# Kernel tuning notes

Measured on AMD Instinct MI355X. Metric: run time of the kernel, lower is better.

## Reference

```python
"""Hybrid parallel-branch backbone for a flow-matching generator over latent tokens.

Inputs:
  x     (BATCH, SEQ, D_MODEL)      noisy latent tokens (flattened grid, row = t // GRID_W, col = t % GRID_W)
  c     (BATCH, D_MODEL)           per-sample conditioning vector (timestep + pooled condition)
  ctx   (BATCH, CTX_LEN, D_MODEL)  context tokens, an un-noised prefix passing through the same layers
  c_ctx (D_MODEL,)                 learned constant modulation vector for the context tokens
  per-layer weights stacked along a leading DEPTH axis
Output:
  (BATCH, SEQ, D_MODEL) latent stream after DEPTH layers.

Each layer: adaLN modulation -> one combined input projection -> two parallel token mixers
(A: GQA with per-head q/k RMSNorm and 2-D axial rotary, latent queries read [ctx keys ; latent keys]
in one softmax; B: multi-scale centred pooling mixer) each multiplied by its own SiLU gate path,
projected to D_MODEL, merged by per-channel sigmoid gates, one output projection, then
DeepNorm post-LayerNorm residual x <- LN(alpha * x + gate * y).
"""
import jax, jax.numpy as jnp
from jax import lax

D_MODEL = 1024
BATCH = 2
SEQ = 16384
DEPTH = 4

GRID_W = 64
CTX_LEN = 256
HEAD_DIM = 128
N_Q_HEADS = D_MODEL // HEAD_DIM
N_KV_HEADS = 2
GROUP = N_Q_HEADS // N_KV_HEADS
ATTN_WIDTH = N_Q_HEADS * HEAD_DIM
KV_WIDTH = N_KV_HEADS * HEAD_DIM
POOL_WIDTH = D_MODEL // 2
POOL_WINDOWS = (2, 4, 8, 16)
N_POOL_GROUPS = 4
POOL_GROUP = POOL_WIDTH // N_POOL_GROUPS
N_IN = 2 * ATTN_WIDTH + 2 * KV_WIDTH + 2 * POOL_WIDTH + 2 * D_MODEL
Q_BLOCK = 128
ROPE_THETA = 10000.0
ROT_AXIS = HEAD_DIM // 2
N_FREQ = ROT_AXIS // 2
EPS = 1e-6
ALPHA = (2 * DEPTH) ** 0.25
BETA = (8 * DEPTH) ** -0.25


def rms_norm(x, g):
    xf = x.astype(jnp.float32)
    y = xf * lax.rsqrt(jnp.mean(xf * xf, axis=-1, keepdims=True) + EPS)
    return (y * g.astype(jnp.float32)).astype(x.dtype)


def layer_norm(x, g, b):
    xf = x.astype(jnp.float32)
    mu = jnp.mean(xf, axis=-1, keepdims=True)
    var = jnp.mean(jnp.square(xf - mu), axis=-1, keepdims=True)
    y = (xf - mu) * lax.rsqrt(var + EPS)
    return (y * g.astype(jnp.float32) + b.astype(jnp.float32)).astype(x.dtype)


def rope_tables(L):
    t = jnp.arange(L, dtype=jnp.int32)
    row = (t // GRID_W).astype(jnp.float32)
    col = (t % GRID_W).astype(jnp.float32)
    inv_freq = 1.0 / (ROPE_THETA ** (jnp.arange(N_FREQ, dtype=jnp.float32) / N_FREQ))
    ang = jnp.stack([row[:, None] * inv_freq[None, :], col[:, None] * inv_freq[None, :]], axis=1)
    return jnp.cos(ang), jnp.sin(ang)


def apply_rope(x, cos, sin):
    xf = x.astype(jnp.float32).reshape(x.shape[:-1] + (2, 2, N_FREQ))
    x1 = xf[..., 0, :]
    x2 = xf[..., 1, :]
    out = jnp.stack([x1 * cos - x2 * sin, x1 * sin + x2 * cos], axis=-2)
    return out.reshape(x.shape).astype(x.dtype)


def split_in(h):
    sizes = (ATTN_WIDTH, KV_WIDTH, KV_WIDTH, ATTN_WIDTH, POOL_WIDTH, POOL_WIDTH, D_MODEL, D_MODEL)
    outs = []
    o = 0
    for s in sizes:
        outs.append(h[..., o:o + s])
        o += s
    return outs


def heads(q, k, v, q_g, k_g):
    B, L = q.shape[0], q.shape[1]
    q = rms_norm(q.reshape(B, L, N_KV_HEADS, GROUP, HEAD_DIM), q_g).transpose(0, 2, 3, 1, 4)
    k = rms_norm(k.reshape(B, L, N_KV_HEADS, HEAD_DIM), k_g).transpose(0, 2, 1, 3)
    v = v.reshape(B, L, N_KV_HEADS, HEAD_DIM).transpose(0, 2, 1, 3)
    return q, k, v


def attend(q, k, v):
    s = jnp.einsum('bgrqd,bgkd->bgrqk', q * (HEAD_DIM ** -0.5), k).astype(jnp.float32)
    p = jax.nn.softmax(s, axis=-1).astype(v.dtype)
    return jnp.einsum('bgrqk,bgkd->bgrqd', p, v)


def latent_attention(q, k_all, v_all):
    B, G, R, L, hd = q.shape
    nb = L // Q_BLOCK
    qb = q.reshape(B, G, R, nb, Q_BLOCK, hd).transpose(3, 0, 1, 2, 4, 5)
    ob = lax.map(lambda qblk: attend(qblk, k_all, v_all), qb)
    return ob.transpose(1, 0, 4, 2, 3, 5).reshape(B, L, G * R * hd)


def context_attention(q, k, v):
    B, G, R, T, hd = q.shape
    return attend(q, k, v).transpose(0, 3, 1, 2, 4).reshape(B, T, G * R * hd)


def window_mean(x, w):
    B, L, C = x.shape
    a = w // 2
    b = w - a
    xf = x.astype(jnp.float32)
    xp = jnp.pad(xf, ((0, 0), (a, b), (0, 0)))
    cs = jnp.concatenate([jnp.zeros((B, 1, C), jnp.float32), jnp.cumsum(xp, axis=1)], axis=1)
    s = cs[:, w:w + L] - cs[:, :L]
    t = jnp.arange(L, dtype=jnp.int32)
    cnt = (jnp.minimum(t + b, L) - jnp.maximum(t - a, 0)).astype(jnp.float32)
    return (s / cnt[None, :, None]).astype(x.dtype)


def pool_mixer(xb, w_pool, pool_scale):
    B, L, _ = xb.shape
    parts = []
    for gi, w in enumerate(POOL_WINDOWS):
        xg = xb[..., gi * POOL_GROUP:(gi + 1) * POOL_GROUP]
        parts.append(window_mean(xg, w) - xg)
    m = jnp.stack(parts, axis=2)
    y = jnp.einsum('blgc,gcd->blgd', m, w_pool).reshape(B, L, POOL_WIDTH)
    return y * pool_scale


def merge(o_attn, z_attn, p_pool, z_pool, g_attn, g_pool, w_br_a, w_br_b, w_out):
    ya = (o_attn * jax.nn.silu(z_attn)) @ w_br_a
    yb = (p_pool * jax.nn.silu(z_pool)) @ w_br_b
    y = jax.nn.sigmoid(g_attn) * ya + jax.nn.sigmoid(g_pool) * yb
    return y @ w_out


def layer(x, cx, c, c_ctx, cos, sin, w_mod, b_mod, w_in, q_g, k_g, w_pool, pool_scale,
          w_br_a, w_br_b, w_out, ln_g, ln_b, update_ctx):
    mod = jax.nn.silu(c) @ w_mod + b_mod
    mod_c = jax.nn.silu(c_ctx) @ w_mod + b_mod
    shift, scale, gate = mod[:, None, :D_MODEL], mod[:, None, D_MODEL:2 * D_MODEL], mod[:, None, 2 * D_MODEL:]
    shift_c, scale_c, gate_c = mod_c[:D_MODEL], mod_c[D_MODEL:2 * D_MODEL], mod_c[2 * D_MODEL:]
    u = x * (1.0 + scale) + shift
    uc = cx * (1.0 + scale_c) + shift_c

    q, k, v, za, xb, zb, ga, gb = split_in(u @ w_in)
    qc_, kc_, vc_, zac, xbc, zbc, gac, gbc = split_in(uc @ w_in)

    q, k, v = heads(q, k, v, q_g, k_g)
    q = apply_rope(q, cos, sin)
    k = apply_rope(k, cos, sin)
    qc, kc, vc = heads(qc_, kc_, vc_, q_g, k_g)

    k_all = jnp.concatenate([kc, k], axis=2)
    v_all = jnp.concatenate([vc, v], axis=2)
    o_lat = latent_attention(q, k_all, v_all)
    p_lat = pool_mixer(xb, w_pool, pool_scale)
    y_lat = merge(o_lat, za, p_lat, zb, ga, gb, w_br_a, w_br_b, w_out)
    x_new = layer_norm(ALPHA * x + gate * y_lat, ln_g, ln_b)

    if update_ctx:
        o_ctx = context_attention(qc, kc, vc)
        p_ctx = pool_mixer(xbc, w_pool, pool_scale)
        y_ctx = merge(o_ctx, zac, p_ctx, zbc, gac, gbc, w_br_a, w_br_b, w_out)
        cx = layer_norm(ALPHA * cx + gate_c * y_ctx, ln_g, ln_b)
    return x_new, cx


def setup_inputs(seed: int = 0) -> dict:
    key = jax.random.key(seed)
    ks = jax.random.split(key, 18)
    f32 = jnp.float32
    n = lambda k, s: jax.random.normal(k, s, f32)
    w_in = n(ks[6], (DEPTH, D_MODEL, N_IN)) * D_MODEL ** -0.5
    v_lo = ATTN_WIDTH + KV_WIDTH
    w_in = w_in.at[:, :, v_lo:v_lo + KV_WIDTH].multiply(BETA)
    return {
        "x": n(ks[0], (BATCH, SEQ, D_MODEL)),
        "c": n(ks[1], (BATCH, D_MODEL)),
        "ctx": n(ks[2], (BATCH, CTX_LEN, D_MODEL)),
        "c_ctx": n(ks[3], (D_MODEL,)),
        "w_mod": n(ks[4], (DEPTH, D_MODEL, 3 * D_MODEL)) * 0.5 * D_MODEL ** -0.5,
        "b_mod": n(ks[5], (DEPTH, 3 * D_MODEL)) * 0.01,
        "w_in": w_in,
        "q_norm": 1.0 + 0.02 * n(ks[7], (DEPTH, HEAD_DIM)),
        "k_norm": 1.0 + 0.02 * n(ks[8], (DEPTH, HEAD_DIM)),
        "w_pool": n(ks[9], (DEPTH, N_POOL_GROUPS, POOL_GROUP, POOL_GROUP)) * POOL_GROUP ** -0.5,
        "pool_scale": 1.0 + 0.1 * n(ks[10], (DEPTH, POOL_WIDTH)),
        "w_br_a": n(ks[11], (DEPTH, ATTN_WIDTH, D_MODEL)) * BETA * ATTN_WIDTH ** -0.5,
        "w_br_b": n(ks[12], (DEPTH, POOL_WIDTH, D_MODEL)) * BETA * POOL_WIDTH ** -0.5,
        "w_out": n(ks[13], (DEPTH, D_MODEL, D_MODEL)) * BETA * D_MODEL ** -0.5,
        "ln_g": 1.0 + 0.02 * n(ks[14], (DEPTH, D_MODEL)),
        "ln_b": 0.02 * n(ks[15], (DEPTH, D_MODEL)),
    }


def reference(x, c, ctx, c_ctx, w_mod, b_mod, w_in, q_norm, k_norm, w_pool, pool_scale,
              w_br_a, w_br_b, w_out, ln_g, ln_b):
    L = x.shape[1]
    cos, sin = rope_tables(L)
    cos = cos.astype(x.dtype)
    sin = sin.astype(x.dtype)
    cx = ctx
    for l in range(DEPTH):
        x, cx = layer(x, cx, c, c_ctx, cos, sin, w_mod[l], b_mod[l], w_in[l], q_norm[l], k_norm[l],
                      w_pool[l], pool_scale[l], w_br_a[l], w_br_b[l], w_out[l], ln_g[l], ln_b[l],
                      update_ctx=(l < DEPTH - 1))
    return x
```

## Files before the change

### kernel.hip

```cpp
#include <hip/hip_runtime.h>
#include <hip/hip_bf16.h>
#include <hip/hip_cooperative_groups.h>
#include <cstdio>
#include <cstdint>
namespace cg = cooperative_groups;

constexpr int DM = 1024, NBATCH = 2, SEQ = 16384, CTXL = 256, DEPTH = 4, HD = 128;
constexpr int TB = SEQ + CTXL;
constexpr int TROWS = NBATCH * TB;
constexpr int NIN = 5632;
constexpr float EPSV = 1e-6f;
constexpr float ALPHA_RES = 1.681792830507429f;
constexpr int NWAVES = 8, NTHREADS = 512;

constexpr size_t SZ_WIN = (size_t)NIN * DM * 2, SZ_WA = (size_t)DM * DM * 2, SZ_WB = (size_t)DM * 512 * 2, SZ_WO = SZ_WA, SZ_WP = (size_t)4 * 128 * 128 * 2;
constexpr size_t WS_WIN = 0;
constexpr size_t WS_WA = WS_WIN + DEPTH * SZ_WIN;
constexpr size_t WS_WB = WS_WA + DEPTH * SZ_WA;
constexpr size_t WS_WO = WS_WB + DEPTH * SZ_WB;
constexpr size_t WS_WP = WS_WO + DEPTH * SZ_WO;
constexpr size_t WS_MOD = WS_WP + DEPTH * SZ_WP;
constexpr size_t WS_ROPE = WS_MOD + (size_t)DEPTH * 3 * 3072 * 4;
constexpr size_t WS_CX = WS_ROPE + 2 * 256 * 32 * 4;
constexpr size_t WS_U = WS_CX + (size_t)512 * DM * 4;
// ... 366 lines not shown
__device__ __forceinline__ void partialSM3(f32x16& p0) { for (int r = 0; r < 16; ++r) p0[r] = __builtin_amdgcn_exp2f(p0[r]); }
__device__ __forceinline__ void qkt3(f32x16& p0, f32x16& p1, const bf16* Ks, const bf16x8* qr, int r32, int hi, const f32x16& cinit) {
  { int cb = (hi * 8) * 2;
    bf16x8 b0 = *reinterpret_cast<const bf16x8*>((const char*)Ks + KSWZ(r32, cb));
    bf16x8 b1 = *reinterpret_cast<const bf16x8*>((const char*)Ks + KSWZ(32 + r32, cb));
    p0 = __builtin_amdgcn_mfma_f32_32x32x16_bf16(b0, qr[0], cinit, 0, 0, 0);
    p1 = __builtin_amdgcn_mfma_f32_32x32x16_bf16(b1, qr[0], cinit, 0, 0, 0); }
  for (int d0 = 1; d0 < 8; ++d0) { int cb = (d0 * 16 + hi * 8) * 2;
    bf16x8 b0 = *reinterpret_cast<const bf16x8*>((const char*)Ks + KSWZ(r32, cb));
    bf16x8 b1 = *reinterpret_cast<const bf16x8*>((const char*)Ks + KSWZ(32 + r32, cb));
    p0 = __builtin_amdgcn_mfma_f32_32x32x16_bf16(b0, qr[d0], p0, 0, 0, 0);
    p1 = __builtin_amdgcn_mfma_f32_32x32x16_bf16(b1, qr[d0], p1, 0, 0, 0); }
}
__device__ __forceinline__ int v_st(int k, int c) { const int kk = (k & ~0xC) | ((k & 4) << 1) | ((k & 8) >> 1); return ((kk >> 3) * 4 + (c >> 5)) * 512 + ((kk & 7) * 32 + (c & 31)) * 2; }
__device__ __forceinline__ int v_rd_base(int lane) { return ((lane & 3) << 3) | (((lane >> 2) & 3) << 6) | (((lane >> 4) & 1) << 5) | (((lane >> 5) & 1) << 8); }
constexpr int v_rd_off(int d0, int ks, int half) { return d0 * 512 + ks * 4096 + half * 2048; }
template <int OFF> __device__ __forceinline__ s16x4 tr_read(int vb) {
  s16x4 r; asm volatile("ds_read_b64_tr_b16 %0, %1 offset:%2" : "=&v"(r) : "v"(vb), "i"(OFF) : "memory"); return r;
}
template <int D0> __device__ __forceinline__ void pv_one(f32x16& od, int vb, bf16x8 pa0, bf16x8 pa1, bf16x8 pa2, bf16x8 pa3) {
  const s16x4 l0 = tr_read<v_rd_off(D0, 0, 0)>(vb), h0 = tr_read<v_rd_off(D0, 0, 1)>(vb), l1 = tr_read<v_rd_off(D0, 1, 0)>(vb), h1 = tr_read<v_rd_off(D0, 1, 1)>(vb);
  const s16x4 l2 = tr_read<v_rd_off(D0, 2, 0)>(vb), h2 = tr_read<v_rd_off(D0, 2, 1)>(vb), l3 = tr_read<v_rd_off(D0, 3, 0)>(vb), h3 = tr_read<v_rd_off(D0, 3, 1)>(vb);
  asm volatile("s_waitcnt lgkmcnt(0)" ::: "memory"); SBAR();
#define PK(L, H) (bf16x8){L[0], L[1], L[2], L[3], H[0], H[1], H[2], H[3]}
  od = __builtin_amdgcn_mfma_f32_32x32x16_bf16(pa0, PK(l0, h0), od, 0, 0, 0);
  od = __builtin_amdgcn_mfma_f32_32x32x16_bf16(pa1, PK(l1, h1), od, 0, 0, 0);
  od = __builtin_amdgcn_mfma_f32_32x32x16_bf16(pa2, PK(l2, h2), od, 0, 0, 0);
  od = __builtin_amdgcn_mfma_f32_32x32x16_bf16(pa3, PK(l3, h3), od, 0, 0, 0);
#undef PK
}
__device__ __forceinline__ void pv_d0(f32x16* o, int vb, bf16x8 pa0, bf16x8 pa1, bf16x8 pa2, bf16x8 pa3) {
  pv_one<0>(o[0], vb, pa0, pa1, pa2, pa3); pv_one<1>(o[1], vb, pa0, pa1, pa2, pa3); pv_one<2>(o[2], vb, pa0, pa1, pa2, pa3); pv_one<3>(o[3], vb, pa0, pa1, pa2, pa3);
}
__device__ __forceinline__ void attn_dense_body(const bf16* Qb, const bf16* __restrict__ Kh, const bf16* __restrict__ Vh, const bf16* __restrict__ Zb,
                                                bf16* Ob, int seq, char* lds, const int wid_in, const float kmax) {
  using St = Stage<bf16>; using SQ = Stage<bf16>; using TQ = bf16;
  int lane = __builtin_amdgcn_mbcnt_hi(~0u, __builtin_amdgcn_mbcnt_lo(~0u, 0u)); asm volatile("" : "+v"(lane));
  const int wid = wid_in, tid = wid * 64 + lane, r32 = lane & 31, hi = lane >> 5;
  bf16* V_lds = (bf16*)lds; bf16* K_lds = (bf16*)(lds + 2 * SHM_V);
  float* ws = (float*)(lds + 2 * SHM_V + 2 * SHM_K) + wid * 64; float* li_l = ws; float* al_l = ws + 32;
  float l_reg = 0; f32x16 o[4] = {}; bf16x8 qr[8];
  const TQ* Qw = Qb + (long)(wid * QBLK + r32) * LDQ + hi * 8;
#pragma unroll
  for (int d0 = 0; d0 < 8; ++d0) qr[d0] = SQ::tobf(SQ::ld8(Qw + d0 * 16));
  float negBC;
  { float ss = 0.f;
#pragma unroll
    for (int d0 = 0; d0 < 8; ++d0)
#pragma unroll
      for (int e = 0; e < 8; ++e) { const float qv = __uint_as_float((unsigned)(unsigned short)qr[d0][e] << 16); ss = fmaf(qv, qv, ss); }
    auto rr = __builtin_amdgcn_permlane32_swap(__float_as_uint(ss), __float_as_uint(ss), false, false);
    ss = __uint_as_float(rr[0]) + __uint_as_float(rr[1]);
    negBC = -(sqrtf(ss) * kmax * (11.313708498984761f * 1.01f) + 0.07f); }
  f32x16 cinit; for (int r = 0; r < 16; ++r) cinit[r] = negBC;
  const int sr = tid >> 4, sc = (tid & 15) * 8, vst0 = v_st(sr, sc), vst1 = v_st(32 + sr, sc);
  const int vb0 = (int)(uintptr_t)V_lds + v_rd_base(lane);
  struct { typename St::T vs0, vs1, ks0, ks1; } sr_[SDEPTH];
#define SLOAD(i, k0) do { sr_[i].vs0 = St::ld8(&Vh[(long)((k0) + sr) * LDK + sc]); sr_[i].vs1 = St::ld8(&Vh[(long)((k0) + 32 + sr) * LDK + sc]); \
    sr_[i].ks0 = St::ld8(&Kh[(long)((k0) + sr) * LDK + sc]); sr_[i].ks1 = St::ld8(&Kh[(long)((k0) + 32 + sr) * LDK + sc]); } while (0)
#define SWRITE(b, i) do { *(bf16x8*)((char*)V_lds + (b) * SHM_V + vst0) = St::tobf(sr_[i].vs0);          \
    *(bf16x8*)((char*)V_lds + (b) * SHM_V + vst1) = St::tobf(sr_[i].vs1); int kc = sc * 2;               \
    *(bf16x8*)((char*)K_lds + (b) * SHM_K + KSWZ(sr, kc)) = St::tobf(sr_[i].ks0);                       \
    *(bf16x8*)((char*)K_lds + (b) * SHM_K + KSWZ(32 + sr, kc)) = St::tobf(sr_[i].ks1); } while (0)
#define SWAIT() do { if constexpr (SDEPTH == 2) asm volatile("s_waitcnt vmcnt(4)" ::: "memory"); else asm volatile("s_waitcnt vmcnt(0)" ::: "memory"); } while (0)
#define RESC(a) do { if (__any((a) < 1.f)) { if (hi == 0) al_l[r32] = (a); asm volatile("s_waitcnt lgkmcnt(0)" ::: "memory"); \
    for (int d = 0; d < 4; ++d) for (int r = 0; r < 16; ++r) o[d][r] *= al_l[crow(r, hi)]; } } while (0)
  f32x16 pA0, pA1, pB0, pB1; bf16x8 pa0, pa1, pa2, pa3; const int NT = seq / KVBLK;
  constexpr int SE = 0, SO = SDEPTH - 1;
  SLOAD(SE, 0); asm volatile("s_waitcnt vmcnt(0)" ::: "memory"); SWRITE(0, SE); __syncthreads();
  qkt3(pA0, pA1, K_lds, qr, r32, hi, cinit); partialSM3(pA0);
  SLOAD(SO, KVBLK); if constexpr (SDEPTH == 2) { if (2 < NT) SLOAD(SE, 2 * KVBLK); }
  SWAIT(); SWRITE(1, SO); __syncthreads();
  for (int j = 1; j + 1 < NT; j += 2) {
    SBAR(); qkt3(pB0, pB1, (bf16*)((char*)K_lds + SHM_K), qr, r32, hi, cinit);
    finishSM2(pA0, pA1, l_reg, pa0, pa1, pa2, pa3); SBAR();
    SLOAD(SO, (j + SDEPTH) * KVBLK); SBAR();
    pv_d0(o, vb0, pa0, pa1, pa2, pa3); partialSM3(pB0);
    __syncthreads(); SWAIT(); SWRITE(0, SE);
    __syncthreads();
    SBAR(); qkt3(pA0, pA1, K_lds, qr, r32, hi, cinit);
    finishSM2(pB0, pB1, l_reg, pa0, pa1, pa2, pa3); SBAR();
    if (SDEPTH == 1 || j + 3 < NT) SLOAD(SE, (j + 1 + SDEPTH) * KVBLK); SBAR();
    pv_d0(o, vb0 + (int)SHM_V, pa0, pa1, pa2, pa3); partialSM3(pA0);
    __syncthreads(); SWAIT(); SWRITE(1, SO);
    __syncthreads();
  }
  SBAR(); qkt3(pB0, pB1, (bf16*)((char*)K_lds + SHM_K), qr, r32, hi, cinit);
  finishSM2(pA0, pA1, l_reg, pa0, pa1, pa2, pa3); SBAR();
  pv_d0(o, vb0, pa0, pa1, pa2, pa3); partialSM3(pB0);
  __syncthreads();
  finishSM2(pB0, pB1, l_reg, pa0, pa1, pa2, pa3); SBAR();
  pv_d0(o, vb0 + (int)SHM_V, pa0, pa1, pa2, pa3);
  { auto rr = __builtin_amdgcn_permlane32_swap(__float_as_uint(l_reg), __float_as_uint(l_reg), false, false); l_reg = __uint_as_float(rr[0]) + __uint_as_float(rr[1]); }
  if (hi == 0) li_l[r32] = l_reg; asm volatile("s_waitcnt lgkmcnt(0)" ::: "memory");
  float rli[16];
#pragma unroll
  for (int r = 0; r < 16; ++r) rli[r] = __builtin_amdgcn_rcpf(li_l[crow(r, hi)]);
  { int lb = (4 * hi) * LDO + r32; asm volatile("" : "+v"(lb));
    unsigned short* Ow = (unsigned short*)Ob + (long)(wid * QBLK) * LDO + lb; const unsigned short* Zw = (const unsigned short*)Zb + (long)(wid * QBLK) * LDO + lb;
#pragma unroll
    for (int r = 0; r < 16; ++r) { const int ro = ((r & 3) + 8 * (r >> 2)) * LDO;
#pragma unroll
      for (int d0 = 0; d0 < 4; ++d0) { const float z = __uint_as_float((unsigned)Zw[ro + d0 * 32] << 16);
        Ow[ro + d0 * 32] = (unsigned short)(cvtpk(o[d0][r] * rli[r] * z, 0.f) & 0xffffu); }
      asm volatile("" ::: "memory"); } }
#undef SLOAD
#undef SWRITE
#undef SWAIT
#undef RESC
}
}

typedef unsigned short bf16_t;
typedef float f32x4 __attribute__((ext_vector_type(4)));
typedef unsigned u32x4 __attribute__((ext_vector_type(4)));
typedef unsigned u32x2v __attribute__((ext_vector_type(2)));
typedef short bf16x8v __attribute__((ext_vector_type(8)));
typedef float f32x16v __attribute__((ext_vector_type(16)));
#define LAS __attribute__((address_space(3)))
#define XB_TMO      128
#define XB_XCNT(j)  (256  + 64 * (j))
#define XB_XSUB(j)  (1280 + 64 * (j))
#define XB_XGEN(j)  (2304 + 64 * (j))
#define XB_TOP      3328
#define XB_TOPGEN   3392
#define XCD_BAR_WORDS 3456
#define XB_SPIN_CAP (1u << 18)

__device__ __forceinline__ unsigned xb_ld(unsigned* p)              { return __hip_atomic_load(p, __ATOMIC_RELAXED, __HIP_MEMORY_SCOPE_AGENT); }
__device__ __forceinline__ unsigned xb_add(unsigned* p, unsigned v) { return __hip_atomic_fetch_add(p, v, __ATOMIC_RELAXED, __HIP_MEMORY_SCOPE_AGENT); }
__device__ __forceinline__ unsigned xb_xcc_id() { return (unsigned)__builtin_amdgcn_s_getreg((3 << 11) | 20) & 0xFu; }
#define XB_SPIN(cond, bar) do { unsigned _sp = 0; while (cond) { __builtin_amdgcn_s_sleep(1); \
    if ((++_sp & 255u) == 0u) { if (xb_ld(&(bar)[XB_TMO])) break; if (_sp > XB_SPIN_CAP) { atomicAdd(&(bar)[XB_TMO], 1u); break; } } } } while (0)

struct XcdBarrier {
    unsigned* bar; unsigned x;
    volatile LAS unsigned* st;
};
// ... 89 lines not shown
    const bf16_t* wp = WPt + (size_t)(g * 128 + r32) * 128 + hh * 8;
    float wq[2 * a]; int rq[2 * a];
#pragma unroll
    for (int q = 0; q < 2 * a; ++q) { const int rr = t - a + q; const bool ok = (rr >= lo) && (rr < hiR); wq[q] = ok ? inv : 0.f; rq[q] = ok ? rr : t; }
#pragma unroll 1
    for (int kk = 0; kk < 8; ++kk) {
        u32x4 wv[2 * a];
#pragma unroll
        for (int q = 0; q < 2 * a; ++q) wv[q] = *(const u32x4*)(xb + (size_t)rq[q] * 512 + kk * 16);
        const u32x4 w = *(const u32x4*)(xb + (size_t)t * 512 + kk * 16);
        const bf16x8v w0 = *(const bf16x8v*)(wp + kk * 16), w1 = *(const bf16x8v*)(wp + 32 * 128 + kk * 16), w2 = *(const bf16x8v*)(wp + 64 * 128 + kk * 16), w3 = *(const bf16x8v*)(wp + 96 * 128 + kk * 16);
        float s[8] = {0.f, 0.f, 0.f, 0.f, 0.f, 0.f, 0.f, 0.f};
#pragma unroll
        for (int q = 0; q < 2 * a; ++q) { const float f = wq[q]; const u32x4 v = wv[q];
            s[0] += f * pg8::bf_lo(v.x); s[1] += f * pg8::bf_hi(v.x); s[2] += f * pg8::bf_lo(v.y); s[3] += f * pg8::bf_hi(v.y); s[4] += f * pg8::bf_lo(v.z); s[5] += f * pg8::bf_hi(v.z); s[6] += f * pg8::bf_lo(v.w); s[7] += f * pg8::bf_hi(v.w); }
        u32x4 mf; mf.x = pk2(s[0] - pg8::bf_lo(w.x), s[1] - pg8::bf_hi(w.x)); mf.y = pk2(s[2] - pg8::bf_lo(w.y), s[3] - pg8::bf_hi(w.y));
        mf.z = pk2(s[4] - pg8::bf_lo(w.z), s[5] - pg8::bf_hi(w.z)); mf.w = pk2(s[6] - pg8::bf_lo(w.w), s[7] - pg8::bf_hi(w.w));
        const bf16x8v mfrag = *reinterpret_cast<bf16x8v*>(&mf);
        acc0 = __builtin_amdgcn_mfma_f32_32x32x16_bf16(w0, mfrag, acc0, 0, 0, 0); acc1 = __builtin_amdgcn_mfma_f32_32x32x16_bf16(w1, mfrag, acc1, 0, 0, 0);
        acc2 = __builtin_amdgcn_mfma_f32_32x32x16_bf16(w2, mfrag, acc2, 0, 0, 0); acc3 = __builtin_amdgcn_mfma_f32_32x32x16_bf16(w3, mfrag, acc3, 0, 0, 0);
    }
    bf16_t* zrow = ZB + (size_t)t * 512 + g * 128; const float* ps = pscale + g * 128;
#define POOL_OUT(ACC, NS) do { _Pragma("unroll") for (int q = 0; q < 4; ++q) { const int n0 = (NS) * 32 + 8 * q + 4 * hh; const u32x2v z = *(const u32x2v*)(zrow + n0); const f32x4 p4 = *(const f32x4*)(ps + n0); \
        u32x2v o; o.x = pk2(ACC[4 * q + 0] * p4[0] * pg8::bf_lo(z.x), ACC[4 * q + 1] * p4[1] * pg8::bf_hi(z.x)); o.y = pk2(ACC[4 * q + 2] * p4[2] * pg8::bf_lo(z.y), ACC[4 * q + 3] * p4[3] * pg8::bf_hi(z.y)); \
        *(u32x2v*)(zrow + n0) = o; } } while (0)
    POOL_OUT(acc0, 0); POOL_OUT(acc1, 1); POOL_OUT(acc2, 2); POOL_OUT(acc3, 3);
#undef POOL_OUT
}
__device__ __forceinline__ void pool_unit(const bf16_t* XB, bf16_t* ZB, const bf16_t* WPt, const float* pscale, int wu, int lane) {
    const int g = wu & 3, R0 = (wu >> 2) * 32;
    if (g == 0) pool_unit_t<0>(XB, ZB, WPt, pscale, R0, lane); else if (g == 1) pool_unit_t<1>(XB, ZB, WPt, pscale, R0, lane);
    else if (g == 2) pool_unit_t<2>(XB, ZB, WPt, pscale, R0, lane); else pool_unit_t<3>(XB, ZB, WPt, pscale, R0, lane);
}

__device__ __forceinline__ void wtile16_mac(f32x4& acc, const bf16_t* Wp, const bf16_t* Ap, int nsteps) {
#pragma unroll 8
    for (int kk = 0; kk < nsteps; ++kk) { const bf16x8v wf = *(const bf16x8v*)(Wp + kk * 32), af = *(const bf16x8v*)(Ap + kk * 32); acc = __builtin_amdgcn_mfma_f32_16x16x32_bf16(wf, af, acc, 0, 0, 0); }
}
__device__ __forceinline__ void ctx_merge_task(unsigned char* wsl, int l, int task, int lane) {
    const int tr = task >> 6, n0c = (task & 63) * 16, b = tr >> 4, r16 = lane & 15, fq = lane >> 4;
    const size_t token = (size_t)b * TB + (size_t)(tr & 15) * 16 + r16;
    f32x4 aa = {0.f, 0.f, 0.f, 0.f}, ab = {0.f, 0.f, 0.f, 0.f};
    wtile16_mac(aa, (const bf16_t*)(wsl + WS_WA + l * SZ_WA) + (size_t)(n0c + r16) * 1024 + fq * 8, (const bf16_t*)(wsl + WS_Q) + token * 1024 + fq * 8, 32);
    wtile16_mac(ab, (const bf16_t*)(wsl + WS_WB + l * SZ_WB) + (size_t)(n0c + r16) * 512 + fq * 8, (const bf16_t*)(wsl + WS_ZB) + token * 512 + fq * 8, 16);
    const size_t off = token * 1024 + n0c + 4 * fq;
    const u32x2v a = *(const u32x2v*)((const bf16_t*)(wsl + WS_GA) + off), g2 = *(const u32x2v*)((const bf16_t*)(wsl + WS_GB) + off); u32x2v o;
    o.x = pk2(aa[0] * pg8::bf_lo(a.x) + ab[0] * pg8::bf_lo(g2.x), aa[1] * pg8::bf_hi(a.x) + ab[1] * pg8::bf_hi(g2.x));
    o.y = pk2(aa[2] * pg8::bf_lo(a.y) + ab[2] * pg8::bf_lo(g2.y), aa[3] * pg8::bf_hi(a.y) + ab[3] * pg8::bf_hi(g2.y));
    *(u32x2v*)((bf16_t*)(wsl + WS_ZA) + off) = o;
}
__device__ __forceinline__ void ctx_out_task(unsigned char* wsl, int l, int task, int lane, const float* gate) {
    const int tr = task >> 6, n0c = (task & 63) * 16, b = tr >> 4, r16 = lane & 15, fq = lane >> 4;
    const size_t token = (size_t)b * TB + (size_t)(tr & 15) * 16 + r16;
    f32x4 acc = {0.f, 0.f, 0.f, 0.f};
    wtile16_mac(acc, (const bf16_t*)(wsl + WS_WO + l * SZ_WO) + (size_t)(n0c + r16) * 1024 + fq * 8, (const bf16_t*)(wsl + WS_ZA) + token * 1024 + fq * 8, 32);
    const f32x4 gv = *(const f32x4*)(gate + n0c + 4 * fq); u32x2v o;
    o.x = pk2(acc[0] * gv[0], acc[1] * gv[1]); o.y = pk2(acc[2] * gv[2], acc[3] * gv[3]);
    *(u32x2v*)((bf16_t*)(wsl + WS_GA) + token * 1024 + n0c + 4 * fq) = o;
}
#define QUEUE_LOOP(CTRWORD, NTASK, CALL) do { unsigned* qc_ = (unsigned*)(wsl + WS_BAR) + (CTRWORD); \
    for (;;) { unsigned wq_ = 0u; if (lane == 0) wq_ = __hip_atomic_fetch_add(qc_, 1u, __ATOMIC_RELAXED, __HIP_MEMORY_SCOPE_AGENT); \
        const int task = __builtin_amdgcn_readfirstlane((int)wq_); if (task >= (NTASK)) break; CALL; } } while (0)

__device__ __forceinline__ void store_u(const f32x4 (&v)[4], const float* mod, bf16_t* urow, int lane) {
#pragma unroll
    for (int j = 0; j < 4; ++j) { const int c = 4 * lane + 256 * j; const f32x4 sh = *(const f32x4*)(mod + c), sc = *(const f32x4*)(mod + 1024 + c);
        const f32x4 u = v[j] * (sc + 1.0f) + sh; u32x2v o; o.x = pk2(u[0], u[1]); o.y = pk2(u[2], u[3]); *(u32x2v*)(urow + c) = o; }
}

__global__ void __launch_bounds__(NTHREADS, 2) mega(Params P) {
    extern __shared__ __attribute__((aligned(16))) unsigned char lds[];
    cg::grid_group grid = cg::this_grid();
    const int wave = __builtin_amdgcn_readfirstlane(threadIdx.x >> 6);
#define LANE_ID() (__builtin_amdgcn_mbcnt_hi(~0u, __builtin_amdgcn_mbcnt_lo(~0u, 0u)))
    const int G = gridDim.x, bid = blockIdx.x, gw = bid * NWAVES + wave, NGW = G * NWAVES;
#define GRID_SYNC() xcd_barrier(xbar, wave == 0 && LANE_ID() == 0)
#define CAS __attribute__((address_space(4)))
#define WSL() const CAS Params* pp = (const CAS Params*)__builtin_amdgcn_kernarg_segment_ptr(); asm volatile("" : "+s"(pp)); unsigned char* wsl = pp->ws; asm volatile("" : "+s"(wsl))
#define U ((bf16_t*)(wsl + WS_U))
#define Q ((bf16_t*)(wsl + WS_Q))
#define Kb ((bf16_t*)(wsl + WS_K))
#define Vb ((bf16_t*)(wsl + WS_V))
#define ZA ((bf16_t*)(wsl + WS_ZA))
#define XB ((bf16_t*)(wsl + WS_XB))
#define ZB ((bf16_t*)(wsl + WS_ZB))
#define MOD ((float*)(wsl + WS_MOD))
#define CX ((float*)(wsl + WS_CX))
#define DELTA ((const bf16_t*)(wsl + WS_GA))
    LAS unsigned char* l3 = (LAS unsigned char*)lds;
    const CAS Params* pp0 = (const CAS Params*)__builtin_amdgcn_kernarg_segment_ptr();
    { volatile LAS unsigned* st = (volatile LAS unsigned*)(l3 + XBST_OFF); if (wave == 0 && LANE_ID() == 0) { st[0] = 0u; st[1] = 0u; st[2] = 0u; st[3] = 0u; } }
    __syncthreads();
    XcdBarrier xbar = xcd_barrier_post((unsigned*)(pp0->ws + WS_BAR), (volatile LAS unsigned*)(l3 + XBST_OFF), wave == 0 && LANE_ID() == 0);
    grid.sync();

// ... 44 lines not shown
        for (int j = 0; j < 4; ++j) v[j] = *(const f32x4*)(xr + 4 * lane + 256 * j);
        store_u(v, MOD + mi * 3072, U + (size_t)r * DM, lane); }
    } else if (sph == 2) {
        {
            WSL(); pg8::Gemm g{U, (const bf16_t*)(wsl + WS_WIN + l * SZ_WIN), TROWS, NIN, DM}; pg8::StaticOrder S; S.init(TROWS, NIN, G, bid);
            pg8::EpiIn E{wsl, pp->q_norm + l * 128, pp->k_norm + l * 128, (LAS float*)(l3 + PART_OFF)};
            pg8::gemm_phase<pg8::EpiIn, pg8::StaticOrder, true, true>(l3, g, S, E, wave);
        }
    } else if (sph == 3) {
        {
            WSL(); int lane = LANE_ID(); asm volatile("" : "+v"(lane)); const bf16_t* WPt = (const bf16_t*)(wsl + WS_WP + l * SZ_WP);
            const int nunits = 1024 + (l < DEPTH - 1 ? 16 : 0);
            float kmax; { const float* kn = pp->k_norm + l * 128; kmax = fmaxf(fabsf(kn[lane]), fabsf(kn[lane + 64]));
#pragma unroll
                for (int o_ = 1; o_ < 64; o_ <<= 1) kmax = fmaxf(kmax, __shfl_xor(kmax, o_)); }
            for (int un = bid; un < nunits; un += G) {
                __syncthreads();
                int b, h, rowq, seq;
                if (un < 1024) { b = un >> 9; h = (un >> 6) & 7; rowq = b * TB + CTXL + (un & 63) * 256; seq = TB; }
                else { const int c = un - 1024; b = c >> 3; h = c & 7; rowq = b * TB; seq = CTXL; }
                const size_t qoff = (size_t)rowq * DM + h * 128, koff = (size_t)b * TB * 256 + (h >> 2) * 128;
                att::attn_dense_body((const att::bf16*)(Q + qoff), (const att::bf16*)(Kb + koff), (const att::bf16*)(Vb + koff), (const att::bf16*)(ZA + qoff), (att::bf16*)(Q + qoff), seq, (char*)lds, wave, kmax);
            }
            { unsigned* qctr = (unsigned*)(wsl + WS_BAR) + 8 + l; const int npool = (l < DEPTH - 1) ? (TROWS / 32) * 4 : (NBATCH * SEQ / 32) * 4;
              for (;;) { unsigned wq = 0u; if (lane == 0) wq = __hip_atomic_fetch_add(qctr, 1u, __ATOMIC_RELAXED, __HIP_MEMORY_SCOPE_AGENT);
                  const int wi = __builtin_amdgcn_readfirstlane((int)wq); if (wi >= npool) break;
                  int wu = wi; if (l == DEPTH - 1) { const int rc = wi >> 2, rcf = rc + (CTXL / 32) * (1 + rc / (SEQ / 32)); wu = (rcf << 2) | (wi & 3); }
                  pool_unit(XB, ZB, WPt, pp->pool_scale + l * 512, wu, lane); } }
        }
    } else if (sph == 4) {
        {
            WSL(); pg8::Gemm g{Q, (const bf16_t*)(wsl + WS_WA + l * SZ_WA), TROWS, DM, DM};
            pg8::EpiGate<0> E{wsl};
            { pg8::StaticOrder S; S.init(NBATCH * SEQ, DM, G, bid); S.skip = 1; pg8::gemm_phase<pg8::EpiGate<0>, pg8::StaticOrder, true, true>(l3, g, S, E, wave); }
        }
        {
            WSL(); pg8::Gemm g{ZB, (const bf16_t*)(wsl + WS_WB + l * SZ_WB), TROWS, DM, 512};
            pg8::EpiGate<1> E{wsl};
            { pg8::StaticOrder S; S.init(NBATCH * SEQ, DM, G, bid); S.skip = 1; pg8::gemm_phase<pg8::EpiGate<1>, pg8::StaticOrder, true, true>(l3, g, S, E, wave); }
        }
        if (l < DEPTH - 1) { WSL(); int lane = LANE_ID(); asm volatile("" : "+v"(lane)); for (int task = gw; task < 2048; task += NGW) ctx_merge_task(wsl, l, task, lane); }
    } else if (sph == 5) {
        {
            WSL(); pg8::Gemm g{ZA, (const bf16_t*)(wsl + WS_WO + l * SZ_WO), TROWS, DM, DM};
            pg8::EpiRes E{MOD + (size_t)l * 3 * 3072, wsl};
            { pg8::StaticOrder S; S.init(NBATCH * SEQ, DM, G, bid); S.skip = 1; pg8::gemm_phase<pg8::EpiRes, pg8::StaticOrder, true, true>(l3, g, S, E, wave); }
        }
        if (l < DEPTH - 1) { WSL(); int lane = LANE_ID(); asm volatile("" : "+v"(lane)); const float* gate_c = MOD + (size_t)l * 3 * 3072 + 2 * 3072 + 2048; for (int task = gw; task < 2048; task += NGW) ctx_out_task(wsl, l, task, lane, gate_c); }
    } else {
        {
            WSL(); int lane = LANE_ID(); asm volatile("" : "+v"(lane)); const float* modl = MOD + (size_t)l * 3 * 3072; const float* lg = pp->ln_g + l * DM; const float* lb = pp->ln_b + l * DM; const bool last = (l == DEPTH - 1);
            const float* xlat = l == 0 ? pp->x : pp->out; const float* xctx = l == 0 ? pp->ctx : CX;
            auto ln_row = [&](const int r, const f32x4 (&vin)[4]) {
                const int b = r / TB, rr = r - b * TB; const bool isctx = rr < CTXL; f32x4 v[4]; float s = 0.f;
#pragma unroll
                for (int j = 0; j < 4; ++j) { v[j] = vin[j]; s += (v[j][0] + v[j][1]) + (v[j][2] + v[j][3]); }
                const float mean = wave_sum(s) * (1.0f / DM); float s2 = 0.f;
#pragma unroll
                for (int j = 0; j < 4; ++j) { v[j] = v[j] - mean; s2 += (v[j][0] * v[j][0] + v[j][1] * v[j][1]) + (v[j][2] * v[j][2] + v[j][3] * v[j][3]); }
                const float rstd = 1.0f / sqrtf(wave_sum(s2) * (1.0f / DM) + EPSV);
                float* xo = isctx ? CX + ((size_t)b * CTXL + rr) * DM : pp->out + ((size_t)b * SEQ + (rr - CTXL)) * DM;
#pragma unroll
                for (int j = 0; j < 4; ++j) { const int c = 4 * lane + 256 * j; v[j] = v[j] * rstd * *(const f32x4*)(lg + c) + *(const f32x4*)(lb + c); *(f32x4*)(xo + c) = v[j]; }
                if (!last) store_u(v, modl + 3 * 3072 + (isctx ? 2 : b) * 3072, U + (size_t)r * DM, lane);
            };
            const int nrows = last ? NBATCH * SEQ : TROWS;
            for (int i0 = gw; i0 < nrows; i0 += 2 * NGW) {
                const int i1 = i0 + NGW; const bool has1 = i1 < nrows;
                const int r0 = last ? i0 + CTXL * (1 + i0 / SEQ) : i0, r1 = has1 ? (last ? i1 + CTXL * (1 + i1 / SEQ) : i1) : r0;
                f32x4 va[4], vb[4]; const float* xa = xrow_c(xlat, xctx, r0); const float* xb_ = xrow_c(xlat, xctx, r1);
                const bf16_t* da = DELTA + (size_t)r0 * DM; const bf16_t* db = DELTA + (size_t)r1 * DM;
#pragma unroll
                for (int j = 0; j < 4; ++j) { const int c = 4 * lane + 256 * j; const f32x4 x0 = *(const f32x4*)(xa + c), x1 = *(const f32x4*)(xb_ + c);
                    const u32x2v d0 = *(const u32x2v*)(da + c), d1 = *(const u32x2v*)(db + c);
                    va[j] = x0 * ALPHA_RES + (f32x4){pg8::bf_lo(d0.x), pg8::bf_hi(d0.x), pg8::bf_lo(d0.y), pg8::bf_hi(d0.y)};
                    vb[j] = x1 * ALPHA_RES + (f32x4){pg8::bf_lo(d1.x), pg8::bf_hi(d1.x), pg8::bf_lo(d1.y), pg8::bf_hi(d1.y)}; }
                ln_row(r0, va); if (has1) ln_row(r1, vb);
            }
        }
    }
    if (ph + 1 < NPH) GRID_SYNC();
// ... 26 lines not shown
```

Measured before the change: 12.23 ms.

## Fold context rows into main GEMMs and transpose PV MFMA operand order

Context-token rows are now covered by the branch-gate and output-projection GEMMs for the non-final layers, replacing the separate per-layer ctx_merge/ctx_out tile loops with their own 16x16 MFMA passes. The attention PV product swaps its MFMA operand order so each lane holds a full row's softmax sum. This removes the LDS round-trip for the row normaliser and lets the epilogue write 64-bit vectorised bf16 stores instead of scattered 16-bit ones. It relies on the GEMM scheduler handling the extra rows and on the new V read layout matching the transposed operand mapping.

```diff
diff --git a/kernel.hip b/kernel.hip
--- a/kernel.hip
+++ b/kernel.hip
@@ -422,6 +422,31 @@
 __device__ __forceinline__ void pv_d0(f32x16* o, int vb, bf16x8 pa0, bf16x8 pa1, bf16x8 pa2, bf16x8 pa3) {
   pv_one<0>(o[0], vb, pa0, pa1, pa2, pa3); pv_one<1>(o[1], vb, pa0, pa1, pa2, pa3); pv_one<2>(o[2], vb, pa0, pa1, pa2, pa3); pv_one<3>(o[3], vb, pa0, pa1, pa2, pa3);
 }
+
+__device__ __forceinline__ void finishSM4(f32x16& p0, f32x16& p1, float& l_reg, bf16x8& pa0, bf16x8& pa1, bf16x8& pa2, bf16x8& pa3) {
+  for (int r = 0; r < 16; ++r) p1[r] = __builtin_amdgcn_exp2f(p1[r]);
+  float ps = 0; for (int r = 0; r < 16; ++r) ps += p0[r]; for (int r = 0; r < 16; ++r) ps += p1[r];
+  l_reg += ps;
+#define PK8(P, BASE, OUT) do { u32x4 w = {cvtpk(P[BASE + 0], P[BASE + 1]), cvtpk(P[BASE + 2], P[BASE + 3]), cvtpk(P[BASE + 4], P[BASE + 5]), cvtpk(P[BASE + 6], P[BASE + 7])}; OUT = *reinterpret_cast<bf16x8*>(&w); } while (0)
+  PK8(p0, 0, pa0); PK8(p0, 8, pa1); PK8(p1, 0, pa2); PK8(p1, 8, pa3);
+#undef PK8
+}
+__device__ __forceinline__ int v_rd_base2(int lane) { return ((lane & 3) << 3) | (((lane >> 2) & 3) << 6) | (((lane >> 4) & 1) << 5) | (((lane >> 5) & 1) << 11); }
+constexpr int v_rd_off2(int d0, int ks, int part) { return d0 * 512 + ks * 4096 + part * 256; }
+template <int D0> __device__ __forceinline__ void pv_one2(f32x16& od, int vb, bf16x8 pa0, bf16x8 pa1, bf16x8 pa2, bf16x8 pa3) {
+  const s16x4 l0 = tr_read<v_rd_off2(D0, 0, 0)>(vb), h0 = tr_read<v_rd_off2(D0, 0, 1)>(vb), l1 = tr_read<v_rd_off2(D0, 1, 0)>(vb), h1 = tr_read<v_rd_off2(D0, 1, 1)>(vb);
+  const s16x4 l2 = tr_read<v_rd_off2(D0, 2, 0)>(vb), h2 = tr_read<v_rd_off2(D0, 2, 1)>(vb), l3 = tr_read<v_rd_off2(D0, 3, 0)>(vb), h3 = tr_read<v_rd_off2(D0, 3, 1)>(vb);
+  asm volatile("s_waitcnt lgkmcnt(0)" ::: "memory"); SBAR();
+#define PK(L, H) (bf16x8){L[0], L[1], L[2], L[3], H[0], H[1], H[2], H[3]}
+  od = __builtin_amdgcn_mfma_f32_32x32x16_bf16(PK(l0, h0), pa0, od, 0, 0, 0);
+  od = __builtin_amdgcn_mfma_f32_32x32x16_bf16(PK(l1, h1), pa1, od, 0, 0, 0);
+  od = __builtin_amdgcn_mfma_f32_32x32x16_bf16(PK(l2, h2), pa2, od, 0, 0, 0);
+  od = __builtin_amdgcn_mfma_f32_32x32x16_bf16(PK(l3, h3), pa3, od, 0, 0, 0);
+#undef PK
+}
+__device__ __forceinline__ void pv_d02(f32x16* o, int vb, bf16x8 pa0, bf16x8 pa1, bf16x8 pa2, bf16x8 pa3) {
+  pv_one2<0>(o[0], vb, pa0, pa1, pa2, pa3); pv_one2<1>(o[1], vb, pa0, pa1, pa2, pa3); pv_one2<2>(o[2], vb, pa0, pa1, pa2, pa3); pv_one2<3>(o[3], vb, pa0, pa1, pa2, pa3);
+}
 __device__ __forceinline__ void attn_dense_body(const bf16* Qb, const bf16* __restrict__ Kh, const bf16* __restrict__ Vh, const bf16* __restrict__ Zb,
                                                 bf16* Ob, int seq, char* lds, const int wid_in, const float kmax) {
   using St = Stage<bf16>; using SQ = Stage<bf16>; using TQ = bf16;
@@ -444,7 +469,7 @@
     negBC = -(sqrtf(ss) * kmax * (11.313708498984761f * 1.01f) + 0.07f); }
   f32x16 cinit; for (int r = 0; r < 16; ++r) cinit[r] = negBC;
   const int sr = tid >> 4, sc = (tid & 15) * 8, vst0 = v_st(sr, sc), vst1 = v_st(32 + sr, sc);
-  const int vb0 = (int)(uintptr_t)V_lds + v_rd_base(lane);
+  const int vb0 = (int)(uintptr_t)V_lds + v_rd_base2(lane);
   struct { typename St::T vs0, vs1, ks0, ks1; } sr_[SDEPTH];
 #define SLOAD(i, k0) do { sr_[i].vs0 = St::ld8(&Vh[(long)((k0) + sr) * LDK + sc]); sr_[i].vs1 = St::ld8(&Vh[(long)((k0) + 32 + sr) * LDK + sc]); \
     sr_[i].ks0 = St::ld8(&Kh[(long)((k0) + sr) * LDK + sc]); sr_[i].ks1 = St::ld8(&Kh[(long)((k0) + 32 + sr) * LDK + sc]); } while (0)
@@ -463,37 +488,35 @@
   SWAIT(); SWRITE(1, SO); __syncthreads();
   for (int j = 1; j + 1 < NT; j += 2) {
     SBAR(); qkt3(pB0, pB1, (bf16*)((char*)K_lds + SHM_K), qr, r32, hi, cinit);
-    finishSM2(pA0, pA1, l_reg, pa0, pa1, pa2, pa3); SBAR();
+    finishSM4(pA0, pA1, l_reg, pa0, pa1, pa2, pa3); SBAR();
     SLOAD(SO, (j + SDEPTH) * KVBLK); SBAR();
-    pv_d0(o, vb0, pa0, pa1, pa2, pa3); partialSM3(pB0);
+    pv_d02(o, vb0, pa0, pa1, pa2, pa3); partialSM3(pB0);
     __syncthreads(); SWAIT(); SWRITE(0, SE);
     __syncthreads();
     SBAR(); qkt3(pA0, pA1, K_lds, qr, r32, hi, cinit);
-    finishSM2(pB0, pB1, l_reg, pa0, pa1, pa2, pa3); SBAR();
+    finishSM4(pB0, pB1, l_reg, pa0, pa1, pa2, pa3); SBAR();
     if (SDEPTH == 1 || j + 3 < NT) SLOAD(SE, (j + 1 + SDEPTH) * KVBLK); SBAR();
-    pv_d0(o, vb0 + (int)SHM_V, pa0, pa1, pa2, pa3); partialSM3(pA0);
+    pv_d02(o, vb0 + (int)SHM_V, pa0, pa1, pa2, pa3); partialSM3(pA0);
     __syncthreads(); SWAIT(); SWRITE(1, SO);
     __syncthreads();
   }
   SBAR(); qkt3(pB0, pB1, (bf16*)((char*)K_lds + SHM_K), qr, r32, hi, cinit);
-  finishSM2(pA0, pA1, l_reg, pa0, pa1, pa2, pa3); SBAR();
-  pv_d0(o, vb0, pa0, pa1, pa2, pa3); partialSM3(pB0);
+  finishSM4(pA0, pA1, l_reg, pa0, pa1, pa2, pa3); SBAR();
+  pv_d02(o, vb0, pa0, pa1, pa2, pa3); partialSM3(pB0);
   __syncthreads();
-  finishSM2(pB0, pB1, l_reg, pa0, pa1, pa2, pa3); SBAR();
-  pv_d0(o, vb0 + (int)SHM_V, pa0, pa1, pa2, pa3);
+  finishSM4(pB0, pB1, l_reg, pa0, pa1, pa2, pa3); SBAR();
+  pv_d02(o, vb0 + (int)SHM_V, pa0, pa1, pa2, pa3);
   { auto rr = __builtin_amdgcn_permlane32_swap(__float_as_uint(l_reg), __float_as_uint(l_reg), false, false); l_reg = __uint_as_float(rr[0]) + __uint_as_float(rr[1]); }
-  if (hi == 0) li_l[r32] = l_reg; asm volatile("s_waitcnt lgkmcnt(0)" ::: "memory");
-  float rli[16];
-#pragma unroll
-  for (int r = 0; r < 16; ++r) rli[r] = __builtin_amdgcn_rcpf(li_l[crow(r, hi)]);
-  { int lb = (4 * hi) * LDO + r32; asm volatile("" : "+v"(lb));
-    unsigned short* Ow = (unsigned short*)Ob + (long)(wid * QBLK) * LDO + lb; const unsigned short* Zw = (const unsigned short*)Zb + (long)(wid * QBLK) * LDO + lb;
-#pragma unroll
-    for (int r = 0; r < 16; ++r) { const int ro = ((r & 3) + 8 * (r >> 2)) * LDO;
-#pragma unroll
-      for (int d0 = 0; d0 < 4; ++d0) { const float z = __uint_as_float((unsigned)Zw[ro + d0 * 32] << 16);
-        Ow[ro + d0 * 32] = (unsigned short)(cvtpk(o[d0][r] * rli[r] * z, 0.f) & 0xffffu); }
-      asm volatile("" ::: "memory"); } }
+  const float rl = __builtin_amdgcn_rcpf(l_reg);
+  { int lb = (wid * QBLK + r32) * LDO + 4 * hi; asm volatile("" : "+v"(lb));
+    unsigned short* Ow = (unsigned short*)Ob + lb; const unsigned short* Zw = (const unsigned short*)Zb + lb;
+#pragma unroll
+    for (int d0 = 0; d0 < 4; ++d0)
+#pragma unroll
+      for (int g = 0; g < 4; ++g) { const int co = d0 * 32 + 8 * g; const unsigned long long zz = *(const unsigned long long*)(Zw + co);
+        const float z0 = __uint_as_float((unsigned)(zz << 16)), z1 = __uint_as_float((unsigned)zz & 0xffff0000u), z2 = __uint_as_float((unsigned)(zz >> 32) << 16), z3 = __uint_as_float((unsigned)(zz >> 32) & 0xffff0000u);
+        const unsigned w0 = cvtpk(o[d0][4 * g + 0] * rl * z0, o[d0][4 * g + 1] * rl * z1), w1 = cvtpk(o[d0][4 * g + 2] * rl * z2, o[d0][4 * g + 3] * rl * z3);
+        *(unsigned long long*)(Ow + co) = (unsigned long long)w0 | ((unsigned long long)w1 << 32); } }
 #undef SLOAD
 #undef SWRITE
 #undef SWAIT
@@ -649,35 +672,6 @@
     if (g == 0) pool_unit_t<0>(XB, ZB, WPt, pscale, R0, lane); else if (g == 1) pool_unit_t<1>(XB, ZB, WPt, pscale, R0, lane);
     else if (g == 2) pool_unit_t<2>(XB, ZB, WPt, pscale, R0, lane); else pool_unit_t<3>(XB, ZB, WPt, pscale, R0, lane);
 }
-
-__device__ __forceinline__ void wtile16_mac(f32x4& acc, const bf16_t* Wp, const bf16_t* Ap, int nsteps) {
-#pragma unroll 8
-    for (int kk = 0; kk < nsteps; ++kk) { const bf16x8v wf = *(const bf16x8v*)(Wp + kk * 32), af = *(const bf16x8v*)(Ap + kk * 32); acc = __builtin_amdgcn_mfma_f32_16x16x32_bf16(wf, af, acc, 0, 0, 0); }
-}
-__device__ __forceinline__ void ctx_merge_task(unsigned char* wsl, int l, int task, int lane) {
-    const int tr = task >> 6, n0c = (task & 63) * 16, b = tr >> 4, r16 = lane & 15, fq = lane >> 4;
-    const size_t token = (size_t)b * TB + (size_t)(tr & 15) * 16 + r16;
-    f32x4 aa = {0.f, 0.f, 0.f, 0.f}, ab = {0.f, 0.f, 0.f, 0.f};
-    wtile16_mac(aa, (const bf16_t*)(wsl + WS_WA + l * SZ_WA) + (size_t)(n0c + r16) * 1024 + fq * 8, (const bf16_t*)(wsl + WS_Q) + token * 1024 + fq * 8, 32);
-    wtile16_mac(ab, (const bf16_t*)(wsl + WS_WB + l * SZ_WB) + (size_t)(n0c + r16) * 512 + fq * 8, (const bf16_t*)(wsl + WS_ZB) + token * 512 + fq * 8, 16);
-    const size_t off = token * 1024 + n0c + 4 * fq;
-    const u32x2v a = *(const u32x2v*)((const bf16_t*)(wsl + WS_GA) + off), g2 = *(const u32x2v*)((const bf16_t*)(wsl + WS_GB) + off); u32x2v o;
-    o.x = pk2(aa[0] * pg8::bf_lo(a.x) + ab[0] * pg8::bf_lo(g2.x), aa[1] * pg8::bf_hi(a.x) + ab[1] * pg8::bf_hi(g2.x));
-    o.y = pk2(aa[2] * pg8::bf_lo(a.y) + ab[2] * pg8::bf_lo(g2.y), aa[3] * pg8::bf_hi(a.y) + ab[3] * pg8::bf_hi(g2.y));
-    *(u32x2v*)((bf16_t*)(wsl + WS_ZA) + off) = o;
-}
-__device__ __forceinline__ void ctx_out_task(unsigned char* wsl, int l, int task, int lane, const float* gate) {
-    const int tr = task >> 6, n0c = (task & 63) * 16, b = tr >> 4, r16 = lane & 15, fq = lane >> 4;
-    const size_t token = (size_t)b * TB + (size_t)(tr & 15) * 16 + r16;
-    f32x4 acc = {0.f, 0.f, 0.f, 0.f};
-    wtile16_mac(acc, (const bf16_t*)(wsl + WS_WO + l * SZ_WO) + (size_t)(n0c + r16) * 1024 + fq * 8, (const bf16_t*)(wsl + WS_ZA) + token * 1024 + fq * 8, 32);
-    const f32x4 gv = *(const f32x4*)(gate + n0c + 4 * fq); u32x2v o;
-    o.x = pk2(acc[0] * gv[0], acc[1] * gv[1]); o.y = pk2(acc[2] * gv[2], acc[3] * gv[3]);
-    *(u32x2v*)((bf16_t*)(wsl + WS_GA) + token * 1024 + n0c + 4 * fq) = o;
-}
-#define QUEUE_LOOP(CTRWORD, NTASK, CALL) do { unsigned* qc_ = (unsigned*)(wsl + WS_BAR) + (CTRWORD); \
-    for (;;) { unsigned wq_ = 0u; if (lane == 0) wq_ = __hip_atomic_fetch_add(qc_, 1u, __ATOMIC_RELAXED, __HIP_MEMORY_SCOPE_AGENT); \
-        const int task = __builtin_amdgcn_readfirstlane((int)wq_); if (task >= (NTASK)) break; CALL; } } while (0)
 
 __device__ __forceinline__ void store_u(const f32x4 (&v)[4], const float* mod, bf16_t* urow, int lane) {
 #pragma unroll
@@ -788,21 +782,19 @@
         {
             WSL(); pg8::Gemm g{Q, (const bf16_t*)(wsl + WS_WA + l * SZ_WA), TROWS, DM, DM};
             pg8::EpiGate<0> E{wsl};
-            { pg8::StaticOrder S; S.init(NBATCH * SEQ, DM, G, bid); S.skip = 1; pg8::gemm_phase<pg8::EpiGate<0>, pg8::StaticOrder, true, true>(l3, g, S, E, wave); }
+            { pg8::StaticOrder S; S.init(l == DEPTH - 1 ? NBATCH * SEQ : TROWS, DM, G, bid); S.skip = (l == DEPTH - 1); pg8::gemm_phase<pg8::EpiGate<0>, pg8::StaticOrder, true, true>(l3, g, S, E, wave); }
         }
         {
             WSL(); pg8::Gemm g{ZB, (const bf16_t*)(wsl + WS_WB + l * SZ_WB), TROWS, DM, 512};
             pg8::EpiGate<1> E{wsl};
-            { pg8::StaticOrder S; S.init(NBATCH * SEQ, DM, G, bid); S.skip = 1; pg8::gemm_phase<pg8::EpiGate<1>, pg8::StaticOrder, true, true>(l3, g, S, E, wave); }
-        }
-        if (l < DEPTH - 1) { WSL(); int lane = LANE_ID(); asm volatile("" : "+v"(lane)); for (int task = gw; task < 2048; task += NGW) ctx_merge_task(wsl, l, task, lane); }
+            { pg8::StaticOrder S; S.init(l == DEPTH - 1 ? NBATCH * SEQ : TROWS, DM, G, bid); S.skip = (l == DEPTH - 1); pg8::gemm_phase<pg8::EpiGate<1>, pg8::StaticOrder, true, true>(l3, g, S, E, wave); }
+        }
     } else if (sph == 5) {
         {
             WSL(); pg8::Gemm g{ZA, (const bf16_t*)(wsl + WS_WO + l * SZ_WO), TROWS, DM, DM};
             pg8::EpiRes E{MOD + (size_t)l * 3 * 3072, wsl};
-            { pg8::StaticOrder S; S.init(NBATCH * SEQ, DM, G, bid); S.skip = 1; pg8::gemm_phase<pg8::EpiRes, pg8::StaticOrder, true, true>(l3, g, S, E, wave); }
-        }
-        if (l < DEPTH - 1) { WSL(); int lane = LANE_ID(); asm volatile("" : "+v"(lane)); const float* gate_c = MOD + (size_t)l * 3 * 3072 + 2 * 3072 + 2048; for (int task = gw; task < 2048; task += NGW) ctx_out_task(wsl, l, task, lane, gate_c); }
+            { pg8::StaticOrder S; S.init(l == DEPTH - 1 ? NBATCH * SEQ : TROWS, DM, G, bid); S.skip = (l == DEPTH - 1); pg8::gemm_phase<pg8::EpiRes, pg8::StaticOrder, true, true>(l3, g, S, E, wave); }
+        }
     } else {
         {
             WSL(); int lane = LANE_ID(); asm volatile("" : "+v"(lane)); const float* modl = MOD + (size_t)l * 3 * 3072; const float* lg = pp->ln_g + l * DM; const float* lb = pp->ln_b + l * DM; const bool last = (l == DEPTH - 1);
```

Measured after the change: 11.98 ms. 2.0% less time.
